# Kernel optimization log

Measured on AMD Instinct MI355X. Metric: run time of the kernel, lower is better.

The kernel has to match this reference:

```python
"""Hybrid streaming-encoder trunk: DEPTH layers of a Griffin-style parallel-branch block.

Each layer:
  mixer sub-layer : adaLN-modulated pre-RMSNorm -> ONE combined input projection whose columns
                    are partitioned into [stick-breaking q | k | v | conv B | conv C | conv x | gate_A | gate_B]
                    branch A: stick-breaking attention (QK-norm, no softmax, no positional encoding,
                              strictly causal, 128-query blocks over the causal key prefix)
                    branch B: short gated convolution y = B * causal_dwconv3(C * x)
                    each branch projected to D_MODEL, merged by per-channel sigmoid gates,
                    then one output projection, adaLN-gated residual add
  channel sub-layer: adaLN-modulated pre-RMSNorm -> SwiGLU FFN -> adaLN-gated residual add

Inputs : x (BATCH, SEQ, D_MODEL) float32, c (BATCH, D_MODEL) float32, per-layer weights stacked on a
         leading DEPTH axis.
Output : (BATCH, SEQ, D_MODEL)
"""
import math
import jax, jax.numpy as jnp
from jax import lax
import numpy as np

D_MODEL = 1024
BATCH = 4
SEQ = 4096
DEPTH = 2

Q_BLOCK = 128
SB_HEADS = 16
SB_HEAD_DIM = D_MODEL // SB_HEADS
SB_WIDTH = SB_HEADS * SB_HEAD_DIM
CONV_WIDTH = D_MODEL
CONV_K = 3
N_BRANCH = 2
FFN_HIDDEN = -(-8 * D_MODEL // (3 * 256)) * 256
IN_WIDTH = 3 * SB_WIDTH + 3 * CONV_WIDTH + N_BRANCH * D_MODEL
EPS = 1e-6


def rmsnorm(x, g):
    xf = x.astype(jnp.float32)
    y = xf * lax.rsqrt(jnp.mean(xf * xf, axis=-1, keepdims=True) + EPS)
    return (y * g.astype(jnp.float32)).astype(x.dtype)


def stick_breaking_attention(q, k, v):
    """q, k, v: (B, S, H, Dh). Strictly causal stick-breaking attention.
    A[t,s] = sigmoid(z_ts) * prod_{s<j<t} (1 - sigmoid(z_tj)),  z = q.k / sqrt(Dh), s < t.
    Returns (B, S, H*Dh)."""
    b, s_len, h, dh = q.shape
    qh = jnp.transpose(q, (0, 2, 1, 3)).astype(jnp.float32)
    kh = jnp.transpose(k, (0, 2, 1, 3)).astype(jnp.float32)
    vh = jnp.transpose(v, (0, 2, 1, 3)).astype(jnp.float32)
    inv_sqrt = 1.0 / math.sqrt(dh)
    outs = []
    for i in range(s_len // Q_BLOCK):
        t0 = i * Q_BLOCK
        n_keys = t0 + Q_BLOCK
        qb = qh[:, :, t0:t0 + Q_BLOCK]
        kp = kh[:, :, :n_keys]
        vp = vh[:, :, :n_keys]
        z = jnp.einsum('bhqd,bhkd->bhqk', qb, kp) * inv_sqrt
        t_idx = t0 + jnp.arange(Q_BLOCK)[:, None]
        s_idx = jnp.arange(n_keys)[None, :]
        mask = s_idx < t_idx
        log_not = jnp.where(mask, jax.nn.log_sigmoid(-z), 0.0)
        excl = lax.cumsum(log_not, axis=3, reverse=True) - log_not
        log_a = jax.nn.log_sigmoid(z) + excl
        a = jnp.where(mask, jnp.exp(log_a), 0.0)
        outs.append(jnp.einsum('bhqk,bhkd->bhqd', a, vp))
    o = jnp.concatenate(outs, axis=2)
    o = jnp.transpose(o, (0, 2, 1, 3)).reshape(b, s_len, h * dh)
    return o.astype(q.dtype)


def causal_dwconv(x, w):
    """x: (B, S, C), w: (CONV_K, C). Causal (left-padded) depthwise convolution."""
    ch = x.shape[-1]
    return lax.conv_general_dilated(
        x, w[:, None, :].astype(x.dtype), window_strides=(1,),
        padding=[(CONV_K - 1, 0)], dimension_numbers=('NWC', 'WIO', 'NWC'),
        feature_group_count=ch)


def setup_inputs(seed: int = 0) -> dict:
    key = jax.random.key(seed)
    ks = jax.random.split(key, 18)
    f32 = jnp.float32

    def nrm(k, shape, fan_in):
        return jax.random.normal(k, shape, f32) * (fan_in ** -0.5)

    def gain(k, shape):
        return 1.0 + 0.02 * jax.random.normal(k, shape, f32)

    return {
        "x": jax.random.normal(ks[0], (BATCH, SEQ, D_MODEL), f32),
        "c": jax.random.normal(ks[1], (BATCH, D_MODEL), f32),
        "ada_w": nrm(ks[2], (DEPTH, D_MODEL, 6 * D_MODEL), D_MODEL),
        "ada_b": 0.02 * jax.random.normal(ks[3], (DEPTH, 6 * D_MODEL), f32),
        "ln1_g": gain(ks[4], (DEPTH, D_MODEL)),
        "w_in": nrm(ks[5], (DEPTH, D_MODEL, IN_WIDTH), D_MODEL),
        "q_norm_g": gain(ks[6], (DEPTH, SB_HEAD_DIM)),
        "k_norm_g": gain(ks[7], (DEPTH, SB_HEAD_DIM)),
        "conv_w": nrm(ks[8], (DEPTH, CONV_K, CONV_WIDTH), CONV_K),
        "w_branch_a": nrm(ks[9], (DEPTH, SB_WIDTH, D_MODEL), SB_WIDTH),
        "w_branch_b": nrm(ks[10], (DEPTH, CONV_WIDTH, D_MODEL), CONV_WIDTH),
        "w_out": nrm(ks[11], (DEPTH, D_MODEL, D_MODEL), D_MODEL),
        "ln2_g": gain(ks[12], (DEPTH, D_MODEL)),
        "w_ffn_gate": nrm(ks[13], (DEPTH, D_MODEL, FFN_HIDDEN), D_MODEL),
        "w_ffn_up": nrm(ks[14], (DEPTH, D_MODEL, FFN_HIDDEN), D_MODEL),
        "w_ffn_down": nrm(ks[15], (DEPTH, FFN_HIDDEN, D_MODEL), FFN_HIDDEN),
    }


def reference(x, c, ada_w, ada_b, ln1_g, w_in, q_norm_g, k_norm_g, conv_w,
              w_branch_a, w_branch_b, w_out, ln2_g, w_ffn_gate, w_ffn_up, w_ffn_down):
    b, s_len, d = x.shape
    split_at = np.cumsum([SB_WIDTH, SB_WIDTH, SB_WIDTH,
                          CONV_WIDTH, CONV_WIDTH, CONV_WIDTH, D_MODEL])
    c_act = jax.nn.silu(c)
    for l in range(DEPTH):
        mod = c_act @ ada_w[l] + ada_b[l]
        sh1, sc1, g1, sh2, sc2, g2 = [m[:, None, :] for m in jnp.split(mod, 6, axis=-1)]

        h = rmsnorm(x, ln1_g[l]) * (1.0 + sc1) + sh1
        p = h @ w_in[l]
        q, k, v, cb, cc, cx, ga, gb = jnp.split(p, split_at, axis=-1)
        q = rmsnorm(q.reshape(b, s_len, SB_HEADS, SB_HEAD_DIM), q_norm_g[l])
        k = rmsnorm(k.reshape(b, s_len, SB_HEADS, SB_HEAD_DIM), k_norm_g[l])
        v = v.reshape(b, s_len, SB_HEADS, SB_HEAD_DIM)
        y_a = stick_breaking_attention(q, k, v)
        y_b = cb * causal_dwconv(cc * cx, conv_w[l])
        merged = (jax.nn.sigmoid(ga) * (y_a @ w_branch_a[l])
                  + jax.nn.sigmoid(gb) * (y_b @ w_branch_b[l]))
        x = x + g1 * (merged @ w_out[l])

        h = rmsnorm(x, ln2_g[l]) * (1.0 + sc2) + sh2
        f = (jax.nn.silu(h @ w_ffn_gate[l]) * (h @ w_ffn_up[l])) @ w_ffn_down[l]
        x = x + g2 * f
    return x
```

## Files before the change

kernel.hip:

```cpp
#include <hip/hip_runtime.h>
#include <hip/hip_cooperative_groups.h>
#include <cstdio>
#include <cstdint>
namespace cg = cooperative_groups;
#ifndef PROBE_SYNCS
#define PROBE_SYNCS 0
#endif
#ifndef PROBE_NOEXIT
#define PROBE_NOEXIT 0
#endif
#ifndef PROBE_DUPGEMM
#define PROBE_DUPGEMM 0
#endif

#define LAS __attribute__((address_space(3)))
typedef unsigned short bf16_t;
typedef short bf16x8 __attribute__((ext_vector_type(8)));
typedef short s16x4 __attribute__((ext_vector_type(4)));
typedef float f32x4 __attribute__((ext_vector_type(4)));
typedef float f32x16 __attribute__((ext_vector_type(16)));
typedef unsigned u32x4 __attribute__((ext_vector_type(4)));
typedef unsigned u32x2 __attribute__((ext_vector_type(2)));
typedef float f32x2_t __attribute__((ext_vector_type(2)));
typedef __bf16 bf16x2_t __attribute__((ext_vector_type(2)));

constexpr int D = 1024, NB = 4, SEQ = 4096, M = NB * SEQ, NH = 16, HD = 64, FF = 2816, INW = 8192, DEPTH = 2;
constexpr float EPS = 1e-6f;
constexpr float LOG2E = 1.4426950408889634f;
constexpr float C2 = 0.125f * LOG2E;
constexpr int NWAVES = 8, NTHREADS = 512;

constexpr size_t MiB = 1u << 20;
constexpr size_t WS_CTL = 0, CTL_BYTES = 256 * 1024;
constexpr size_t WS_W = 1 * MiB;
constexpr size_t W_IN = 0, W_A = 16 * MiB, W_B = 18 * MiB, W_O = 20 * MiB, W_GU = 22 * MiB, W_D = 33 * MiB, W_LAYER = 38 * MiB + 512 * 1024;
constexpr size_t WS_ACT = 78 * MiB;
constexpr size_t REG = 32 * MiB;
constexpr size_t R_H = WS_ACT, R_A = WS_ACT + REG, R_B = WS_ACT + 2 * REG, R_C = WS_ACT + 3 * REG, R_D = WS_ACT + 4 * REG, WS_END = WS_ACT + 5 * REG;
static_assert(WS_W + 2 * W_LAYER <= WS_ACT, "weights");
static_assert((size_t)M * FF * 2 <= 3 * REG, "ffn hidden fits R_A..R_C");

__device__ __forceinline__ unsigned cvt_pk(float lo, float hi) { f32x2_t v = {lo, hi}; bf16x2_t b = __builtin_convertvector(v, bf16x2_t); return __builtin_bit_cast(unsigned, b); }
__device__ __forceinline__ float bf_lo(unsigned u) { return __uint_as_float(u << 16); }
__device__ __forceinline__ float bf_hi(unsigned u) { return __uint_as_float(u & 0xffff0000u); }
__device__ __forceinline__ float shx(float v, int o, int lane) { return __int_as_float(__builtin_amdgcn_ds_bpermute((lane ^ o) << 2, __float_as_int(v))); }
__device__ __forceinline__ float wave_sum(float v, int lane) {
#pragma unroll
    for (int o = 1; o < 64; o <<= 1) v += shx(v, o, lane);
    return v;
}
__device__ __forceinline__ int lane_id_opaque() { int l; asm volatile("v_mbcnt_lo_u32_b32 %0, -1, 0\n\tv_mbcnt_hi_u32_b32 %0, -1, %0" : "=v"(l)); return l; }
__device__ __forceinline__ float fast_exp2(float x) { return __builtin_amdgcn_exp2f(x); }
__device__ __forceinline__ float fast_log2(float x) { return __builtin_amdgcn_logf(x); }
__device__ __forceinline__ float fast_rcp(float x) { return __builtin_amdgcn_rcpf(x); }
__device__ __forceinline__ float sigmoidf_(float x) { return fast_rcp(1.0f + fast_exp2(-x * LOG2E)); }

namespace pg8 {
constexpr int BM = 256, BK = 64, HALF = 128, HTB = HALF * BK * 2, STAGE_BYTES = 8 * HTB, NXCD = 8, WGM = 8;
__host__ __device__ __forceinline__ int lds_byte(int r, int c) { const int st = (r >> 4) * 2 + (c >> 5), rr = r & 15, cc = c & 31, ob = rr * 64 + cc * 2; return st * 1024 + (ob ^ (((ob >> 9) & 1) << 5)); }
__host__ __device__ __forceinline__ void stage_rc(int b, int& R, int& C) { const int st = b / 1024, sb = b % 1024, swz = sb ^ (((sb >> 9) & 1) << 5); R = (st >> 1) * 16 + swz / 64; C = (st & 1) * 32 + (swz % 64) / 2; }

struct Unit { const char* A; const char* B; int pm, pn, kind; };

struct TileOrder {
    int nM, nN, nwg;
    __device__ __forceinline__ void init(int Mr, int N) { nM = Mr / BM; nN = N / BM; nwg = nM * nN; }
    __device__ __forceinline__ void map(int wgid, int& pm, int& pn) const {
        { const int q = nwg / NXCD, r = nwg % NXCD, xcd = wgid % NXCD, off = wgid / NXCD; wgid = (xcd < r ? xcd * (q + 1) : r * (q + 1) + (xcd - r) * q) + off; }
        const int nig = WGM * nN, gid = wgid / nig, fm = gid * WGM, gsz = (nM - fm) < WGM ? (nM - fm) : WGM;
        pm = fm + ((wgid % nig) % gsz); pn = (wgid % nig) / gsz;
    }
};
struct SchedPlain {
    TileOrder T; int G, c; const char* A; const char* B; size_t tstep;
    __device__ __forceinline__ bool next(int i, Unit& u) const {
        const long L = (long)i * G + c; if (L >= T.nwg) return false;
        T.map((int)L, u.pm, u.pn); u.A = A + (size_t)u.pm * tstep; u.B = B + (size_t)u.pn * tstep; u.kind = 0; return true;
    }
};
struct SchedBranch {
    TileOrder T; int G, c; const char* ws; const char* wl; size_t tstep;
    __device__ __forceinline__ bool next(int i, Unit& u) const {
        const long L = (long)(i >> 2) * G + c; if (L >= T.nwg) return false;
        T.map((int)L, u.pm, u.pn); const int sub = i & 3; u.kind = sub;
        const size_t oa = (sub == 1) ? R_B : ((sub == 3) ? R_A : R_H);
        const size_t ob = (sub == 0) ? (W_IN + (size_t)6144 * D * 2) : (sub == 1) ? W_A : (sub == 2) ? (W_IN + (size_t)7168 * D * 2) : W_B;
        u.A = ws + oa + (size_t)u.pm * tstep; u.B = wl + ob + (size_t)u.pn * tstep; return true;
    }
};

template <class Epi, class Sched>
__device__ __forceinline__ void gemm_phase(LAS unsigned char* lds, const int K, const Sched& S, const Epi& E, const int wid) {
    const int lane = lane_id_opaque(), tid = wid * 64 + lane, wr = wid >> 2, wc = wid & 3, fr = lane & 15, fq = lane >> 4;
    const int nt = K / BK;
    unsigned voff[2];
#pragma unroll
    for (int i = 0; i < 2; ++i) { int R, C; stage_rc(tid * 16 + i * 8192, R, C); voff[i] = (unsigned)(R * K + C) * 2u; }
    const size_t kstep = (size_t)(BK * 2);
    const size_t hstep = (size_t)HALF * K * 2;
    const unsigned ldsw = (unsigned)wid * 1024u;
    const int aoff = lds_byte(wr * 64 + fr, fq * 8), boff = lds_byte(wc * 32 + fr, fq * 8);
#define PG8_SA(b, h) (((b) * 2 + (h)) * HTB)
#define PG8_SB(b, h) ((4 + (b) * 2 + (h)) * HTB)
#define PG8_STAGE(bufoff, gbase) do { _Pragma("unroll") for (int _i = 0; _i < 2; ++_i) \
        __builtin_amdgcn_global_load_lds((const unsigned*)((const char*)(gbase) + voff[_i]), (LAS unsigned*)(lds + (bufoff) + ldsw + _i * 8192), 16, 0, 0); } while (0)
#define PG8_LDA(dst, b, h) do { _Pragma("unroll") for (int m = 0; m < 4; ++m) _Pragma("unroll") for (int k = 0; k < 2; ++k) dst[m][k] = *(const LAS bf16x8*)(lds + PG8_SA(b, h) + aoff + m * 2048 + k * 1024); } while (0)
#define PG8_LDB(dst, b, h) do { _Pragma("unroll") for (int n = 0; n < 2; ++n) _Pragma("unroll") for (int k = 0; k < 2; ++k) dst[n][k] = *(const LAS bf16x8*)(lds + PG8_SB(b, h) + boff + n * 2048 + k * 1024); } while (0)
#define PG8_MMA(ai, bj, At, Bt) do { __builtin_amdgcn_s_setprio(1); _Pragma("unroll") for (int m = 0; m < 4; ++m) _Pragma("unroll") for (int n = 0; n < 2; ++n) _Pragma("unroll") for (int k = 0; k < 2; ++k) \
        acc[ai][bj][m][n] = __builtin_amdgcn_mfma_f32_16x16x32_bf16(Bt[n][k], At[m][k], acc[ai][bj][m][n], 0, 0, 0); __builtin_amdgcn_s_setprio(0); } while (0)
#define PG8_WAIT_V(n) asm volatile("s_waitcnt vmcnt(" #n ")" ::: "memory")
#define PG8_WAIT_L(n) asm volatile("s_waitcnt lgkmcnt(" #n ")" ::: "memory")
#define PG8_BAR __builtin_amdgcn_s_barrier()
#define PG8_SCHED __builtin_amdgcn_sched_barrier(0)
    Unit cur, nxt; int ui = 0;
    if (!S.next(0, cur)) return;
    f32x4 acc[2][2][4][2];
#pragma unroll
    for (int a = 0; a < 2; ++a)
#pragma unroll
        for (int b = 0; b < 2; ++b)
#pragma unroll
            for (int m = 0; m < 4; ++m)
#pragma unroll
                for (int n = 0; n < 2; ++n) acc[a][b][m][n] = (f32x4){0.f, 0.f, 0.f, 0.f};
    bf16x8 At[4][2], B0[2][2], B1[2][2];
    const char* cA = cur.A; const char* cB = cur.B;
    PG8_STAGE(PG8_SB(0, 0), cB); PG8_STAGE(PG8_SB(0, 1), cB + hstep); PG8_STAGE(PG8_SA(0, 0), cA); PG8_STAGE(PG8_SA(0, 1), cA + hstep);
    if (wr == 1) PG8_BAR;
    PG8_WAIT_V(2); PG8_BAR;
    PG8_STAGE(PG8_SB(1, 0), cB + kstep); PG8_STAGE(PG8_SA(1, 0), cA + kstep); PG8_STAGE(PG8_SB(1, 1), cB + hstep + kstep);
    PG8_WAIT_V(6); PG8_BAR;
    for (;;) {
        const bool has_next = S.next(ui + 1, nxt);
        const char* nA = has_next ? nxt.A : cA; const char* nB = has_next ? nxt.B : cB;
        for (int t = 0; t < nt; t += 2) {
            const bool last = (t == nt - 2);
            const char* a1 = cA + (size_t)(t + 1) * kstep;
            const char* a2 = last ? nA : cA + (size_t)(t + 2) * kstep; const char* b2 = last ? nB : cB + (size_t)(t + 2) * kstep;
            const char* a3 = a2 + kstep; const char* b3 = b2 + kstep;
            PG8_LDB(B0, 0, 0); PG8_LDB(B1, 0, 1); PG8_SCHED; PG8_LDA(At, 0, 0); PG8_STAGE(PG8_SA(1, 1), a1 + hstep);
            PG8_WAIT_V(8); PG8_WAIT_L(0); PG8_BAR; PG8_MMA(0, 0, At, B0); PG8_MMA(0, 1, At, B1); PG8_BAR; PG8_SCHED;
            PG8_LDA(At, 0, 1); PG8_STAGE(PG8_SB(0, 0), b2); PG8_STAGE(PG8_SB(0, 1), b2 + hstep); PG8_STAGE(PG8_SA(0, 0), a2);
            PG8_WAIT_V(8); PG8_WAIT_L(0); PG8_BAR; PG8_MMA(1, 0, At, B0); PG8_MMA(1, 1, At, B1); PG8_BAR; PG8_SCHED;
            PG8_LDB(B0, 1, 0); PG8_LDB(B1, 1, 1); PG8_SCHED; PG8_LDA(At, 1, 0); PG8_STAGE(PG8_SA(0, 1), a2 + hstep);
            PG8_WAIT_V(8); PG8_WAIT_L(0); PG8_BAR; PG8_MMA(0, 0, At, B0); PG8_MMA(0, 1, At, B1); PG8_BAR; PG8_SCHED;
            PG8_LDA(At, 1, 1); PG8_STAGE(PG8_SB(1, 0), b3); PG8_STAGE(PG8_SB(1, 1), b3 + hstep); PG8_STAGE(PG8_SA(1, 0), a3);
            PG8_WAIT_V(8); PG8_WAIT_L(0); PG8_BAR; PG8_MMA(1, 0, At, B0); PG8_MMA(1, 1, At, B1); PG8_BAR; PG8_SCHED;
        }
        if (wr == 0) PG8_BAR;
        { const int l2 = lane_id_opaque(); E(acc, cur, wr, wc, l2 & 15, l2 >> 4); }
        if (!has_next) break;
#pragma unroll
        for (int a = 0; a < 2; ++a)
#pragma unroll
            for (int b = 0; b < 2; ++b)
#pragma unroll
                for (int m = 0; m < 4; ++m)
#pragma unroll
                    for (int n = 0; n < 2; ++n) acc[a][b][m][n] = (f32x4){0.f, 0.f, 0.f, 0.f};
        cur = nxt; cA = nA; cB = nB; ++ui;
        if (wr == 1) PG8_BAR;
    }
    PG8_WAIT_V(0);
    PG8_BAR;
#undef PG8_SA
#undef PG8_SB
#undef PG8_STAGE
#undef PG8_LDA
#undef PG8_LDB
#undef PG8_MMA
#undef PG8_WAIT_V
#undef PG8_WAIT_L
#undef PG8_BAR
#undef PG8_SCHED
}

__device__ __forceinline__ u32x4 pack8(const f32x4& a, const f32x4& b) { u32x4 w; w.x = cvt_pk(a[0], a[1]); w.y = cvt_pk(a[2], a[3]); w.z = cvt_pk(b[0], b[1]); w.w = cvt_pk(b[2], b[3]); return w; }

struct EpiRegions {
    bf16_t* base;
    __device__ __forceinline__ void operator()(const f32x4 (&acc)[2][2][4][2], const Unit& u, int wr, int wc, int fr, int fq) const {
        bf16_t* dst = base + (size_t)(u.pn >> 2) * ((size_t)M * D);
        const int col = (u.pn & 3) * 256 + wc * 64 + fq * 8, row0 = u.pm * BM + wr * 64 + fr;
#pragma unroll
        for (int ai = 0; ai < 2; ++ai)
#pragma unroll
            for (int m = 0; m < 4; ++m) { bf16_t* rp = dst + (size_t)(row0 + ai * HALF + m * 16) * D + col;
#pragma unroll
                for (int bj = 0; bj < 2; ++bj) *(u32x4*)(rp + bj * 32) = pack8(acc[ai][bj][m][0], acc[ai][bj][m][1]); }
    }
};
struct EpiQKV {
    bf16_t* q; bf16_t* k; bf16_t* vt; const float* gq; const float* gk;
    __device__ __forceinline__ void operator()(const f32x4 (&acc)[2][2][4][2], const Unit& u, int wr, int wc, int fr, int fq) const {
        const int region = u.pn >> 2, head = (u.pn & 3) * 4 + wc, row0 = u.pm * BM + wr * 64 + fr;
        if (region == 2) {
            const int b = row0 >> 12;
            bf16_t* vb = vt + ((size_t)(b * NH + head) * HD) * SEQ;
#pragma unroll
            for (int ai = 0; ai < 2; ++ai)
#pragma unroll
                for (int m = 0; m < 4; ++m) { const int s = (row0 + ai * HALF + m * 16) & (SEQ - 1);
#pragma unroll
                    for (int bj = 0; bj < 2; ++bj)
#pragma unroll
                        for (int n = 0; n < 2; ++n)
#pragma unroll
                            for (int j = 0; j < 4; ++j) { const int d = bj * 32 + fq * 8 + n * 4 + j; const unsigned w = cvt_pk(acc[ai][bj][m][n][j], 0.f);
                                vb[(size_t)d * SEQ + s] = (bf16_t)(w & 0xffffu); } }
        } else {
            const float* g = region == 0 ? gq : gk; const float sc = region == 0 ? C2 : 1.0f;
            bf16_t* dst = region == 0 ? q : k;
            f32x4 gv[2][2];
#pragma unroll
            for (int bj = 0; bj < 2; ++bj)
#pragma unroll
                for (int n = 0; n < 2; ++n) gv[bj][n] = *(const f32x4*)(g + bj * 32 + fq * 8 + n * 4) * sc;
            const int col = head * 64 + fq * 8;
#pragma unroll
            for (int ai = 0; ai < 2; ++ai)
#pragma unroll
                for (int m = 0; m < 4; ++m) {
                    float ss = 0.f;
#pragma unroll
                    for (int bj = 0; bj < 2; ++bj)
#pragma unroll
                        for (int n = 0; n < 2; ++n) { const f32x4 x = acc[ai][bj][m][n]; ss += (x[0] * x[0] + x[1] * x[1]) + (x[2] * x[2] + x[3] * x[3]); }
                    ss += shx(ss, 16, fr + 16 * fq); ss += shx(ss, 32, fr + 16 * fq);
                    const float r = 1.0f / sqrtf(ss * (1.0f / 64.0f) + EPS);
                    bf16_t* rp = dst + (size_t)(row0 + ai * HALF + m * 16) * D + col;
#pragma unroll
                    for (int bj = 0; bj < 2; ++bj) { const f32x4 a = acc[ai][bj][m][0] * r * gv[bj][0], b2 = acc[ai][bj][m][1] * r * gv[bj][1]; *(u32x4*)(rp + bj * 32) = pack8(a, b2); }
                }
        }
    }
};
struct EpiBranch {
    bf16_t* S1; bf16_t* TM;
    __device__ __forceinline__ void operator()(const f32x4 (&acc)[2][2][4][2], const Unit& u, int wr, int wc, int fr, int fq) const {
        const int col = u.pn * 256 + wc * 64 + fq * 8, row0 = u.pm * BM + wr * 64 + fr, kind = u.kind;
#pragma unroll
        for (int ai = 0; ai < 2; ++ai)
#pragma unroll
            for (int m = 0; m < 4; ++m) { const size_t off = (size_t)(row0 + ai * HALF + m * 16) * D + col;
#pragma unroll
                for (int bj = 0; bj < 2; ++bj) {
                    f32x4 a = acc[ai][bj][m][0], b = acc[ai][bj][m][1];
                    if (kind == 0 || kind == 2) {
#pragma unroll
                        for (int j = 0; j < 4; ++j) { a[j] = sigmoidf_(a[j]); b[j] = sigmoidf_(b[j]); }
                        *(u32x4*)(S1 + off + bj * 32) = pack8(a, b);
                    } else {
                        const u32x4 g = *(const u32x4*)(S1 + off + bj * 32);
                        a[0] *= bf_lo(g.x); a[1] *= bf_hi(g.x); a[2] *= bf_lo(g.y); a[3] *= bf_hi(g.y);
                        b[0] *= bf_lo(g.z); b[1] *= bf_hi(g.z); b[2] *= bf_lo(g.w); b[3] *= bf_hi(g.w);
                        if (kind == 3) { const u32x4 t = *(const u32x4*)(TM + off + bj * 32);
                            a[0] += bf_lo(t.x); a[1] += bf_hi(t.x); a[2] += bf_lo(t.y); a[3] += bf_hi(t.y);
                            b[0] += bf_lo(t.z); b[1] += bf_hi(t.z); b[2] += bf_lo(t.w); b[3] += bf_hi(t.w); }
                        *(u32x4*)(TM + off + bj * 32) = pack8(a, b);
                    }
                } }
    }
};
struct EpiResid {
    const float* xin; float* xout; const float* gmod;
    __device__ __forceinline__ void operator()(const f32x4 (&acc)[2][2][4][2], const Unit& u, int wr, int wc, int fr, int fq) const {
        const int col = u.pn * 256 + wc * 64 + fq * 8, row0 = u.pm * BM + wr * 64 + fr, b = row0 >> 12;
        f32x4 gv[2][2];
#pragma unroll
        for (int bj = 0; bj < 2; ++bj)
#pragma unroll
            for (int n = 0; n < 2; ++n) gv[bj][n] = *(const f32x4*)(gmod + b * 6144 + col + bj * 32 + n * 4);
#pragma unroll
        for (int ai = 0; ai < 2; ++ai)
#pragma unroll
            for (int m = 0; m < 4; ++m) { const size_t off = (size_t)(row0 + ai * HALF + m * 16) * D + col;
#pragma unroll
                for (int bj = 0; bj < 2; ++bj)
#pragma unroll
                    for (int n = 0; n < 2; ++n) { const f32x4 xo = *(const f32x4*)(xin + off + bj * 32 + n * 4); *(f32x4*)(xout + off + bj * 32 + n * 4) = xo + gv[bj][n] * acc[ai][bj][m][n]; } }
    }
};
struct EpiGU {
    bf16_t* f;
    __device__ __forceinline__ void operator()(const f32x4 (&acc)[2][2][4][2], const Unit& u, int wr, int wc, int fr, int fq) const {
        const int col = u.pn * 128 + wc * 32 + fq * 8, row0 = u.pm * BM + wr * 64 + fr;
#pragma unroll
        for (int ai = 0; ai < 2; ++ai)
#pragma unroll
            for (int m = 0; m < 4; ++m) {
                f32x4 o[2];
#pragma unroll
                for (int n = 0; n < 2; ++n)
#pragma unroll
                    for (int j = 0; j < 4; ++j) { const float gt = acc[ai][0][m][n][j]; o[n][j] = gt * sigmoidf_(gt) * acc[ai][1][m][n][j]; }
                *(u32x4*)(f + (size_t)(row0 + ai * HALF + m * 16) * FF + col) = pack8(o[0], o[1]);
            }
    }
};
}

#define LDS_WAIT() asm volatile("s_waitcnt lgkmcnt(0)" ::: "memory")
__device__ __forceinline__ void transpose_item(const float* W, int N, int K, int n0, bf16_t* WT, int a0, int k0, LAS float* scr, int lane) {
#pragma unroll 8
    for (int i = 0; i < 32; ++i) { const int kk = 2 * i + (lane >> 5); scr[kk * 33 + (lane & 31)] = W[(size_t)(k0 + kk) * N + n0 + (lane & 31)]; }
    LDS_WAIT(); asm volatile("" ::: "memory");
    const int c = lane & 7;
#pragma unroll
    for (int j = 0; j < 4; ++j) { const int s = (lane >> 3) + 8 * j; const int lo = 8 * ((s >> 2) & 3) + 4 * (s >> 4) + (s & 3);
        const LAS float* sp = scr + (8 * c) * 33 + lo;
        u32x4 o; o.x = cvt_pk(sp[0 * 33], sp[1 * 33]); o.y = cvt_pk(sp[2 * 33], sp[3 * 33]); o.z = cvt_pk(sp[4 * 33], sp[5 * 33]); o.w = cvt_pk(sp[6 * 33], sp[7 * 33]);
        *(u32x4*)(WT + (size_t)(a0 + s) * K + k0 + 8 * c) = o; }
    LDS_WAIT(); asm volatile("" ::: "memory");
}

struct Params { const float* in[16]; float* out; unsigned char* ws; };

__device__ __forceinline__ void phase0(const Params& p, LAS unsigned char* lds, int gw, int NGW, int wave, int lane) {
    LAS float* scr = (LAS float*)(lds + wave * 16384);
    constexpr int I_IN = 256 * 16, I_SQ = 32 * 16, I_GU = 176 * 16, I_D = 32 * 44, I_LAYER = I_IN + 3 * I_SQ + I_GU + I_D;
    constexpr int I_MOD = 2 * 32 * 24;
    for (int it = gw; it < I_MOD; it += NGW) {
        const int l = it / (32 * 24), r = it % (32 * 24), kc = r / 24, nb = r % 24;
        const float* aw = p.in[2] + (size_t)l * D * 6144 + (size_t)(kc * 32) * 6144 + nb * 256 + lane * 4;
        const float* c = p.in[1];
        f32x4 a[4];
#pragma unroll
        for (int b = 0; b < 4; ++b) a[b] = (f32x4){0.f, 0.f, 0.f, 0.f};
#pragma unroll 8
        for (int k = 0; k < 32; ++k) { const f32x4 w = *(const f32x4*)(aw + (size_t)k * 6144);
#pragma unroll
            for (int b = 0; b < 4; ++b) { const float cv = c[b * D + kc * 32 + k]; const float sv = cv * sigmoidf_(cv); a[b] += w * sv; } }
        float* mp = (float*)(p.ws + R_D) + ((size_t)(l * 32 + kc) * 4) * 6144 + nb * 256 + lane * 4;
#pragma unroll
        for (int b = 0; b < 4; ++b) *(f32x4*)(mp + (size_t)b * 6144) = a[b];
    }
    for (int it = gw; it < DEPTH * I_LAYER; it += NGW) {
        const int l = it / I_LAYER; int r = it % I_LAYER;
        unsigned char* wl = p.ws + WS_W + (size_t)l * W_LAYER;
        if (r < I_IN) { const int kb = r / 256, g = r % 256; const int pn = g >> 3, bj = (g >> 2) & 1, wc = g & 3;
            transpose_item(p.in[5] + (size_t)l * D * INW, INW, D, 256 * pn + 64 * wc + 32 * bj, (bf16_t*)(wl + W_IN), 32 * g, 64 * kb, scr, lane); continue; }
        r -= I_IN;
        if (r < 3 * I_SQ) { const int which = r / I_SQ; r %= I_SQ; const int kb = r / 32, g = r % 32; const int pn = g >> 3, bj = (g >> 2) & 1, wc = g & 3;
            const float* src = p.in[9 + which] + (size_t)l * D * D; bf16_t* dst = (bf16_t*)(wl + (which == 0 ? W_A : which == 1 ? W_B : W_O));
            transpose_item(src, D, D, 256 * pn + 64 * wc + 32 * bj, dst, 32 * g, 64 * kb, scr, lane); continue; }
        r -= 3 * I_SQ;
        if (r < I_GU) { const int kb = r / 176, g = r % 176; const int pn = g >> 3, bj = (g >> 2) & 1, wc = g & 3;
            const float* src = p.in[bj ? 14 : 13] + (size_t)l * D * FF;
            transpose_item(src, FF, D, 128 * pn + 32 * wc, (bf16_t*)(wl + W_GU), 32 * g, 64 * kb, scr, lane); continue; }
        r -= I_GU;
        { const int kb = r / 32, g = r % 32; const int pn = g >> 3, bj = (g >> 2) & 1, wc = g & 3;
            transpose_item(p.in[15] + (size_t)l * FF * D, D, FF, 256 * pn + 64 * wc + 32 * bj, (bf16_t*)(wl + W_D), 32 * g, 64 * kb, scr, lane); }
    }
}

__device__ __forceinline__ void norm_phase(const float* x, const float* g, const float* modl, int sh_off, int sc_off, bf16_t* h, int gw, int NGW) {
    const int lane = lane_id_opaque();
    for (int m = gw; m < M; m += NGW) {
        const int b = m >> 12;
        const f32x4* xr = (const f32x4*)(x + (size_t)m * D) + lane;
        f32x4 v[4]; float s = 0.f;
#pragma unroll
        for (int j = 0; j < 4; ++j) { v[j] = xr[64 * j]; s += (v[j][0] * v[j][0] + v[j][1] * v[j][1]) + (v[j][2] * v[j][2] + v[j][3] * v[j][3]); }
        const float r = 1.0f / sqrtf(wave_sum(s, lane) * (1.0f / D) + EPS);
        u32x2* o8 = (u32x2*)(h + (size_t)m * D) + lane;
#pragma unroll
        for (int j = 0; j < 4; ++j) { const int col = 4 * (64 * j + lane);
            const f32x4 gg = *(const f32x4*)(g + col), sc = *(const f32x4*)(modl + b * 6144 + sc_off + col), sh = *(const f32x4*)(modl + b * 6144 + sh_off + col);
            const f32x4 y = (v[j] * r * gg) * (sc + 1.0f) + sh;
            u32x2 w; w.x = cvt_pk(y[0], y[1]); w.y = cvt_pk(y[2], y[3]); o8[64 * j] = w; }
    }
}

__device__ __forceinline__ void conv_phase(bf16_t* cb, const bf16_t* cc, const bf16_t* cx, const float* cw, int gt0, int NT) {
    const int gt = gt0 + lane_id_opaque();
    for (int it = gt; it < (M / 16) * (D / 8); it += NT) {
        const int c8 = it & 127, run = it >> 7, t0 = run * 16, ch = c8 * 8;
        float w0[8], w1[8], w2[8];
#pragma unroll
        for (int i = 0; i < 8; ++i) { w0[i] = cw[ch + i]; w1[i] = cw[D + ch + i]; w2[i] = cw[2 * D + ch + i]; }
        float um2[8], um1[8];
#pragma unroll
        for (int i = 0; i < 8; ++i) { um2[i] = 0.f; um1[i] = 0.f; }
        if ((t0 & (SEQ - 1)) != 0) {
            const u32x4 a2 = *(const u32x4*)(cc + (size_t)(t0 - 2) * D + ch), b2 = *(const u32x4*)(cx + (size_t)(t0 - 2) * D + ch);
            const u32x4 a1 = *(const u32x4*)(cc + (size_t)(t0 - 1) * D + ch), b1 = *(const u32x4*)(cx + (size_t)(t0 - 1) * D + ch);
#pragma unroll
            for (int i = 0; i < 4; ++i) { um2[2 * i] = bf_lo(a2[i]) * bf_lo(b2[i]); um2[2 * i + 1] = bf_hi(a2[i]) * bf_hi(b2[i]);
                um1[2 * i] = bf_lo(a1[i]) * bf_lo(b1[i]); um1[2 * i + 1] = bf_hi(a1[i]) * bf_hi(b1[i]); }
        }
#pragma unroll 4
        for (int t = 0; t < 16; ++t) {
            const size_t off = (size_t)(t0 + t) * D + ch;
            const u32x4 a = *(const u32x4*)(cc + off), b = *(const u32x4*)(cx + off), e = *(const u32x4*)(cb + off);
            float u[8], y[8];
#pragma unroll
            for (int i = 0; i < 4; ++i) { u[2 * i] = bf_lo(a[i]) * bf_lo(b[i]); u[2 * i + 1] = bf_hi(a[i]) * bf_hi(b[i]); }
#pragma unroll
            for (int i = 0; i < 4; ++i) {
                y[2 * i] = bf_lo(e[i]) * (w0[2 * i] * um2[2 * i] + w1[2 * i] * um1[2 * i] + w2[2 * i] * u[2 * i]);
                y[2 * i + 1] = bf_hi(e[i]) * (w0[2 * i + 1] * um2[2 * i + 1] + w1[2 * i + 1] * um1[2 * i + 1] + w2[2 * i + 1] * u[2 * i + 1]); }
            u32x4 o; o.x = cvt_pk(y[0], y[1]); o.y = cvt_pk(y[2], y[3]); o.z = cvt_pk(y[4], y[5]); o.w = cvt_pk(y[6], y[7]);
            *(u32x4*)(cb + off) = o;
#pragma unroll
            for (int i = 0; i < 8; ++i) { um2[i] = um1[i]; um1[i] = u[i]; }
        }
    }
}

#define MFMA32(a, b, c) __builtin_amdgcn_mfma_f32_32x32x16_bf16((a), (b), (c), 0, 0, 0)
constexpr float SB_EXIT = PROBE_NOEXIT ? -3.0e38f : -200.0f;
__device__ __forceinline__ void attn_task(bf16_t* QO, const bf16_t* Kp, const bf16_t* VT, int b, int h, int qblk, int lane) {
    const int n = lane & 31, hh = lane >> 5, t0 = qblk * 32;
    bf16_t* qrow = QO + (size_t)(b * SEQ + t0 + n) * D + h * HD;
    bf16x8 qf[4];
#pragma unroll
    for (int kk = 0; kk < 4; ++kk) qf[kk] = *(const bf16x8*)(qrow + kk * 16 + hh * 8);
    f32x16 o0, o1;
#pragma unroll
    for (int r = 0; r < 16; ++r) { o0[r] = 0.f; o1[r] = 0.f; }
    float carry = 0.f;
    const bf16_t* kbase = Kp + (size_t)(b * SEQ + n) * D + h * HD + hh * 8;
    const bf16_t* vbase = VT + ((size_t)(b * NH + h) * HD + n) * SEQ + 4 * hh;
    bf16x8 kf[4];
#pragma unroll
    for (int kk = 0; kk < 4; ++kk) kf[kk] = *(const bf16x8*)(kbase + (size_t)t0 * D + kk * 16);
    for (int kb = qblk; kb >= 0; --kb) {
        const int j0 = kb * 32;
        s16x4 vf[2][2][2];
#pragma unroll
        for (int mb = 0; mb < 2; ++mb)
#pragma unroll
            for (int s = 0; s < 2; ++s)
#pragma unroll
                for (int hf = 0; hf < 2; ++hf) vf[mb][s][hf] = *(const s16x4*)(vbase + (size_t)mb * 32 * SEQ + j0 + 16 * s + 8 * hf);
        f32x16 sa;
#pragma unroll
        for (int r = 0; r < 16; ++r) sa[r] = 0.f;
#pragma unroll
        for (int kk = 0; kk < 4; ++kk) sa = MFMA32(kf[kk], qf[kk], sa);
        if (kb > 0) {
#pragma unroll
            for (int kk = 0; kk < 4; ++kk) kf[kk] = *(const bf16x8*)(kbase + (size_t)(j0 - 32) * D + kk * 16);
        }
        float lb[16], la[16];
        const bool diag = (kb == qblk);
#pragma unroll
        for (int r = 0; r < 16; ++r) {
            const float z = sa[r];
            const float e = fast_exp2(-fabsf(z));
            const float sp = fmaxf(z, 0.f) + fast_log2(1.0f + e);
            float l = -sp;
            if (diag) { const int ki = (r & 3) + 8 * (r >> 2) + 4 * hh; if (ki >= n) l = 0.f; }
            lb[r] = l; la[r] = z - sp;
        }
        float g[4], pg[4];
#pragma unroll
        for (int q = 0; q < 4; ++q) g[q] = (lb[4 * q] + lb[4 * q + 1]) + (lb[4 * q + 2] + lb[4 * q + 3]);
#pragma unroll
        for (int q = 0; q < 4; ++q) pg[q] = shx(g[q], 32, lane);
        float so = 0.f, sp_e = 0.f;
        float a[16];
#pragma unroll
        for (int q = 3; q >= 0; --q) {
            const float base = carry + so + sp_e + (hh == 0 ? pg[q] : 0.f);
            const float e3 = base, e2 = e3 + lb[4 * q + 3], e1 = e2 + lb[4 * q + 2], e0 = e1 + lb[4 * q + 1];
            a[4 * q + 3] = fast_exp2(la[4 * q + 3] + e3); a[4 * q + 2] = fast_exp2(la[4 * q + 2] + e2);
            a[4 * q + 1] = fast_exp2(la[4 * q + 1] + e1); a[4 * q + 0] = fast_exp2(la[4 * q + 0] + e0);
            so += g[q]; sp_e += pg[q];
        }
        carry += so + sp_e;
        if (diag) {
#pragma unroll
            for (int r = 0; r < 16; ++r) { const int ki = (r & 3) + 8 * (r >> 2) + 4 * hh; if (ki >= n) a[r] = 0.f; }
        }
#pragma unroll
        for (int s = 0; s < 2; ++s) {
            u32x4 pw; pw.x = cvt_pk(a[8 * s + 0], a[8 * s + 1]); pw.y = cvt_pk(a[8 * s + 2], a[8 * s + 3]); pw.z = cvt_pk(a[8 * s + 4], a[8 * s + 5]); pw.w = cvt_pk(a[8 * s + 6], a[8 * s + 7]);
            const bf16x8 pf = __builtin_bit_cast(bf16x8, pw);
            const bf16x8 v0 = __builtin_shufflevector(vf[0][s][0], vf[0][s][1], 0, 1, 2, 3, 4, 5, 6, 7);
            const bf16x8 v1 = __builtin_shufflevector(vf[1][s][0], vf[1][s][1], 0, 1, 2, 3, 4, 5, 6, 7);
            o0 = MFMA32(v0, pf, o0); o1 = MFMA32(v1, pf, o1);
        }
        if (!__any(carry > SB_EXIT)) break;
    }
#pragma unroll
    for (int q = 0; q < 4; ++q) {
        u32x2 w0, w1; w0.x = cvt_pk(o0[4 * q], o0[4 * q + 1]); w0.y = cvt_pk(o0[4 * q + 2], o0[4 * q + 3]); w1.x = cvt_pk(o1[4 * q], o1[4 * q + 1]); w1.y = cvt_pk(o1[4 * q + 2], o1[4 * q + 3]);
        *(u32x2*)(qrow + 8 * q + 4 * hh) = w0; *(u32x2*)(qrow + 32 + 8 * q + 4 * hh) = w1;
    }
}
__device__ __forceinline__ void attn_phase(bf16_t* QO, const bf16_t* Kp, const bf16_t* VT, int gw, int NGW) {
    const int lane = lane_id_opaque();
    constexpr int NQB = SEQ / 32, NTASK = NB * NH * NQB;
    int i = 0;
    for (int tau = gw; tau < NTASK; tau += NGW, ++i) {
        const int bh = tau / NQB, qr = tau % NQB, qblk = (i & 1) ? (NQB - 1 - qr) : qr;
        attn_task(QO, Kp, VT, bh / NH, bh % NH, qblk, lane);
    }
}


#define XB_TMO      128
#define XB_XCNT(j)  (256  + 64 * (j))
#define XB_XSUB(j)  (1280 + 64 * (j))
#define XB_XGEN(j)  (2304 + 64 * (j))
#define XB_TOP      3328
#define XB_TOPGEN   3392
#define XCD_BAR_WORDS 3456
#define XB_SPIN_CAP (1u << 18)
__device__ __forceinline__ unsigned xb_ld(unsigned* p)              { return __hip_atomic_load(p, __ATOMIC_RELAXED, __HIP_MEMORY_SCOPE_AGENT); }
__device__ __forceinline__ unsigned xb_add(unsigned* p, unsigned v) { return __hip_atomic_fetch_add(p, v, __ATOMIC_RELAXED, __HIP_MEMORY_SCOPE_AGENT); }
__device__ __forceinline__ unsigned xb_xcc_id() { return (unsigned)__builtin_amdgcn_s_getreg((3 << 11) | 20) & 0xFu; }
#define XB_SPIN(cond, bar) do { unsigned _sp = 0; while (cond) { __builtin_amdgcn_s_sleep(1); \
    if ((++_sp & 255u) == 0u) { if (xb_ld(&(bar)[XB_TMO])) break; if (_sp > XB_SPIN_CAP) { atomicAdd(&(bar)[XB_TMO], 1u); break; } } } } while (0)
struct XcdBarrier { unsigned* bar; unsigned x; volatile LAS unsigned* st; };
__device__ __forceinline__ XcdBarrier xcd_barrier_post(unsigned* bar, volatile LAS unsigned* st, int tid) {
    XcdBarrier b; b.bar = bar; b.x = xb_xcc_id(); b.st = st;
    if (tid == 0) (void)xb_add(&bar[XB_XCNT(b.x)], 1u);
    return b;
}
__device__ __forceinline__ void xcd_barrier_complete(unsigned* bar, unsigned x, unsigned& nloc, unsigned& nx) {
    const unsigned G = gridDim.x * gridDim.y * gridDim.z;
    unsigned sum, cnt, mine, sp = 0u;
    for (;;) {
        sum = 0u; cnt = 0u; mine = 0u;
#pragma unroll
        for (unsigned j = 0; j < 16; ++j) { const unsigned c = xb_ld(&bar[XB_XCNT(j)]); sum += c; cnt += (c > 0u) ? 1u : 0u; mine = (j == x) ? c : mine; }
        if (sum == G) break;
        __builtin_amdgcn_s_sleep(1);
        if ((++sp & 255u) == 0u) { if (xb_ld(&bar[XB_TMO])) break; if (sp > XB_SPIN_CAP) { atomicAdd(&bar[XB_TMO], 1u); break; } }
    }
    nloc = mine > 0u ? mine : 1u; nx = cnt > 0u ? cnt : 1u;
}
__device__ __forceinline__ void xcd_barrier(const XcdBarrier& b, bool leader) {
    asm volatile("s_waitcnt vmcnt(0)" ::: "memory");
    __syncthreads();
    if (leader) {
        unsigned* bar = b.bar;
        __builtin_amdgcn_s_waitcnt(0);
        unsigned nloc = b.st[0], nx = b.st[1];
        if (nloc == 0u) { xcd_barrier_complete(bar, b.x, nloc, nx); b.st[0] = nloc; b.st[1] = nx; }
        const unsigned old = xb_add(&bar[XB_XSUB(b.x)], 1u);
        const unsigned gen = old / nloc;
        if (old + 1u == (gen + 1u) * nloc) {
            __builtin_amdgcn_fence(__ATOMIC_RELEASE, "agent");
            asm volatile("s_waitcnt vmcnt(0)" ::: "memory");
            const unsigned og = xb_add(&bar[XB_TOP], 1u);
            const unsigned tg = og / nx;
            if (og + 1u == (tg + 1u) * nx) xb_add(&bar[XB_TOPGEN], 1u);
            else XB_SPIN(xb_ld(&bar[XB_TOPGEN]) == tg, bar);
            __builtin_amdgcn_fence(__ATOMIC_ACQUIRE, "agent");
            xb_add(&bar[XB_XGEN(b.x)], 1u);
            asm volatile("s_waitcnt vmcnt(0)" ::: "memory");
        } else {
            XB_SPIN(xb_ld(&bar[XB_XGEN(b.x)]) == gen, bar);
            __builtin_amdgcn_fence(__ATOMIC_ACQUIRE, "agent");
            asm volatile("s_waitcnt vmcnt(0)" ::: "memory");
        }
    }
    __syncthreads();
}

constexpr int LDS_BYTES = 131072 + 1024;
__global__ void __launch_bounds__(NTHREADS, 2) fwd_kernel(Params p) {
    extern __shared__ __attribute__((aligned(16))) unsigned char lds_raw[];
    LAS unsigned char* lds = (LAS unsigned char*)lds_raw;
    cg::grid_group grid = cg::this_grid();
#define CG_SYNC() do { asm volatile("s_waitcnt vmcnt(0)" ::: "memory"); grid.sync(); __builtin_amdgcn_fence(__ATOMIC_ACQUIRE, "agent"); asm volatile("s_waitcnt vmcnt(0)" ::: "memory"); } while (0)
#define GRID_SYNC() xcd_barrier(xb, leader)
    const int tid0 = threadIdx.x, wave = __builtin_amdgcn_readfirstlane(tid0 >> 6);
    const int G = gridDim.x, bx = blockIdx.x;
    const int gw = bx * NWAVES + wave, NGW = G * NWAVES, NT = G * NTHREADS;
    unsigned char* ws = p.ws;
    float* mod = (float*)(ws + WS_CTL);
    bf16_t* Rh = (bf16_t*)(ws + R_H); bf16_t* Ra = (bf16_t*)(ws + R_A); bf16_t* Rb = (bf16_t*)(ws + R_B); bf16_t* Rc = (bf16_t*)(ws + R_C); bf16_t* Rd = (bf16_t*)(ws + R_D);

    unsigned* barw = (unsigned*)(ws + WS_CTL + 200 * 1024);
    volatile LAS unsigned* bst = (volatile LAS unsigned*)(lds + 131072);
    const bool leader = (wave == 0) && (lane_id_opaque() == 0);
    if (leader) { bst[0] = 0u; bst[1] = 0u; }
    if (bx == 0) { const int t = wave * 64 + lane_id_opaque(); for (int i = t; i < XCD_BAR_WORDS; i += NTHREADS) barw[i] = 0u; }
    phase0(p, lds, gw, NGW, wave, lane_id_opaque());
    CG_SYNC();
    const XcdBarrier xb = xcd_barrier_post(barw, bst, leader ? 0 : 1);
#pragma unroll 1
    for (int i = 0; i < PROBE_SYNCS; ++i) GRID_SYNC();
    {
        const int gt = bx * NTHREADS + wave * 64 + lane_id_opaque();
        for (int it = gt; it < 2 * 4 * 1536; it += NT) {
            const int l = it / 6144, r = it % 6144, b = r / 1536, n4 = r % 1536;
            f32x4 a = *(const f32x4*)(p.in[3] + l * 6144 + n4 * 4);
            const float* mp = (const float*)(ws + R_D) + ((size_t)(l * 32) * 4 + b) * 6144 + n4 * 4;
#pragma unroll 8
            for (int kc = 0; kc < 32; ++kc) a += *(const f32x4*)(mp + (size_t)kc * 4 * 6144);
            *(f32x4*)(mod + (size_t)(l * 4 + b) * 6144 + n4 * 4) = a;
        }
    }
    GRID_SYNC();

#pragma unroll 1
    for (int l = 0; l < DEPTH; ++l) {
        const float* modl = mod + (size_t)l * 4 * 6144;
        const unsigned char* wl = ws + WS_W + (size_t)l * W_LAYER;
        const float* xin = (l == 0) ? p.in[0] : p.out;
        norm_phase(xin, p.in[4] + l * D, modl, 0, 1024, Rh, gw, NGW);
        GRID_SYNC();
        { pg8::SchedPlain S; S.T.init(M, 3072); S.G = G; S.c = bx; S.A = (const char*)Rh; S.B = (const char*)(wl + W_IN) + (size_t)3072 * D * 2; S.tstep = (size_t)256 * D * 2;
          pg8::EpiRegions E{Ra};
          pg8::gemm_phase(lds, D, S, E, wave);
          if (PROBE_DUPGEMM) pg8::gemm_phase(lds, D, S, E, wave); }
        GRID_SYNC();
        conv_phase(Ra, Rb, Rc, p.in[8] + (size_t)l * 3 * D, bx * NTHREADS + wave * 64, NT);
        GRID_SYNC();
        { pg8::SchedPlain S; S.T.init(M, 3072); S.G = G; S.c = bx; S.A = (const char*)Rh; S.B = (const char*)(wl + W_IN); S.tstep = (size_t)256 * D * 2;
          pg8::EpiQKV E{Rb, Rc, Rd, p.in[6] + l * HD, p.in[7] + l * HD};
          pg8::gemm_phase(lds, D, S, E, wave); }
        GRID_SYNC();
        attn_phase(Rb, Rc, Rd, gw, NGW);
        GRID_SYNC();
        { pg8::SchedBranch S; S.T.init(M, D); S.G = G; S.c = bx; S.ws = (const char*)ws; S.wl = (const char*)wl; S.tstep = (size_t)256 * D * 2;
          pg8::EpiBranch E{Rd, Rc};
          pg8::gemm_phase(lds, D, S, E, wave); }
        GRID_SYNC();
        { pg8::SchedPlain S; S.T.init(M, D); S.G = G; S.c = bx; S.A = (const char*)Rc; S.B = (const char*)(wl + W_O); S.tstep = (size_t)256 * D * 2;
          pg8::EpiResid E{xin, p.out, modl + 2048};
          pg8::gemm_phase(lds, D, S, E, wave); }
        GRID_SYNC();
        norm_phase(p.out, p.in[12] + l * D, modl, 3072, 4096, Rh, gw, NGW);
        GRID_SYNC();
        { pg8::SchedPlain S; S.T.init(M, 2 * FF); S.G = G; S.c = bx; S.A = (const char*)Rh; S.B = (const char*)(wl + W_GU); S.tstep = (size_t)256 * D * 2;
          pg8::EpiGU E{Ra};
          pg8::gemm_phase(lds, D, S, E, wave);
          if (PROBE_DUPGEMM) pg8::gemm_phase(lds, D, S, E, wave); }
        GRID_SYNC();
        { pg8::SchedPlain S; S.T.init(M, D); S.G = G; S.c = bx; S.A = (const char*)Ra; S.B = (const char*)(wl + W_D); S.tstep = (size_t)256 * FF * 2;
          pg8::EpiResid E{p.out, p.out, modl + 5120};
          pg8::gemm_phase(lds, FF, S, E, wave); }
        if (l + 1 < DEPTH) GRID_SYNC();
    }
}

extern "C" void kernel_launch(void* const* d_in, const int* in_sizes, int n_in, void* d_out, int out_size, void* d_ws, size_t ws_size, hipStream_t stream) {
    static int grid_blocks = 0;
    if (grid_blocks == 0) {
        if (n_in != 16 || out_size != M * D || ws_size < WS_END) { fprintf(stderr, "kernel_launch: unexpected shapes (n_in %d out %d ws %zu need %zu)\n", n_in, out_size, ws_size, (size_t)WS_END); grid_blocks = -1; return; }
        int dev = 0, cus = 0, per_cu = 0;
        hipGetDevice(&dev);
        hipDeviceGetAttribute(&cus, hipDeviceAttributeMultiprocessorCount, dev);
        hipFuncSetAttribute((const void*)fwd_kernel, hipFuncAttributeMaxDynamicSharedMemorySize, LDS_BYTES);
        hipOccupancyMaxActiveBlocksPerMultiprocessor(&per_cu, (const void*)fwd_kernel, NTHREADS, LDS_BYTES);
        (void)hipGetLastError();
        if (per_cu < 1) { fprintf(stderr, "kernel_launch: occupancy query says %d blocks per CU\n", per_cu); per_cu = 1; }
        grid_blocks = cus;
    }
    if (grid_blocks < 0) return;
    Params p{};
    for (int i = 0; i < 16; ++i) p.in[i] = (const float*)d_in[i];
    p.out = (float*)d_out; p.ws = (unsigned char*)d_ws;
    void* args[] = {&p};
    hipError_t e = hipLaunchCooperativeKernel((const void*)fwd_kernel, dim3(grid_blocks), dim3(NTHREADS), args, LDS_BYTES, stream);
    if (e != hipSuccess) fprintf(stderr, "cooperative launch failed: %s (grid %d)\n", hipGetErrorString(e), grid_blocks);
}
```

Baseline: 1.897 ms.

## Compute stick-breaking weights in linear domain and peel diagonal attention step

Rewrites the stick-breaking attention inner loop to work with products of (1 - sigmoid) in the linear domain: one exp2 and one reciprocal per score replace the exp2/log2 softplus plus a second exp2 on log-space sums. The early-exit test now compares the running product against a tiny threshold, and the diagonal block is peeled into a templated step so the causal masking is removed from off-diagonal iterations. The grid-sync macro now applies the acquire fence on one wave followed by a block barrier. Several PROBE duplicate-phase macros are added, all off by default. The risk is float underflow and precision loss in the running product versus the log-space form.

```diff
diff --git a/kernel.hip b/kernel.hip
--- a/kernel.hip
+++ b/kernel.hip
@@ -5,6 +5,15 @@
 namespace cg = cooperative_groups;
 #ifndef PROBE_SYNCS
 #define PROBE_SYNCS 0
+#endif
+#ifndef PROBE_DUPP0
+#define PROBE_DUPP0 0
+#endif
+#ifndef PROBE_DUP46
+#define PROBE_DUP46 0
+#endif
+#ifndef PROBE_DUPNORM
+#define PROBE_DUPNORM 0
 #endif
 #ifndef PROBE_NOEXIT
 #define PROBE_NOEXIT 0
@@ -409,84 +418,81 @@
 }
 
 #define MFMA32(a, b, c) __builtin_amdgcn_mfma_f32_32x32x16_bf16((a), (b), (c), 0, 0, 0)
-constexpr float SB_EXIT = PROBE_NOEXIT ? -3.0e38f : -200.0f;
+constexpr float SB_EXIT = PROBE_NOEXIT ? -1.0f : 1.0e-37f;
+__device__ __forceinline__ float vmin_(float a, float b) { float r; asm("v_min_f32_e32 %0, %1, %2" : "=v"(r) : "v"(a), "v"(b)); return r; }
+struct AttnState { f32x16 o0, o1; float P; bf16x8 kf[4]; };
+template <bool DIAG>
+__device__ __forceinline__ void attn_step(AttnState& st, const bf16x8 (&qf)[4], const bf16_t* kbase, const bf16_t* vbase, int j0, bool more, int n, int hh, int lane) {
+    s16x4 vf[2][2][2];
+#pragma unroll
+    for (int mb = 0; mb < 2; ++mb)
+#pragma unroll
+        for (int s = 0; s < 2; ++s)
+#pragma unroll
+            for (int hf = 0; hf < 2; ++hf) vf[mb][s][hf] = *(const s16x4*)(vbase + (size_t)mb * 32 * SEQ + j0 + 16 * s + 8 * hf);
+    f32x16 sa;
+#pragma unroll
+    for (int r = 0; r < 16; ++r) sa[r] = 0.f;
+#pragma unroll
+    for (int kk = 0; kk < 4; ++kk) sa = MFMA32(st.kf[kk], qf[kk], sa);
+    if (more) {
+#pragma unroll
+        for (int kk = 0; kk < 4; ++kk) st.kf[kk] = *(const bf16x8*)(kbase + (size_t)(j0 - 32) * D + kk * 16);
+    }
+    float om[16], be[16];
+#pragma unroll
+    for (int r = 0; r < 16; ++r) {
+        const float e = fast_exp2(vmin_(sa[r], 80.0f));
+        float o = fast_rcp(1.0f + e), b = e * o;
+        if (DIAG) { const int ki = (r & 3) + 8 * (r >> 2) + 4 * hh; if (ki >= n) { o = 1.0f; b = 0.f; } }
+        om[r] = o; be[r] = b;
+    }
+    float g[4], pg[4];
+#pragma unroll
+    for (int q = 0; q < 4; ++q) g[q] = (om[4 * q] * om[4 * q + 1]) * (om[4 * q + 2] * om[4 * q + 3]);
+#pragma unroll
+    for (int q = 0; q < 4; ++q) pg[q] = shx(g[q], 32, lane);
+    float run = st.P;
+    float a[16];
+#pragma unroll
+    for (int q = 3; q >= 0; --q) {
+        const float c3 = (hh == 0) ? run * pg[q] : run;
+        const float c2 = c3 * om[4 * q + 3], c1 = c2 * om[4 * q + 2], c0 = c1 * om[4 * q + 1];
+        a[4 * q + 3] = be[4 * q + 3] * c3; a[4 * q + 2] = be[4 * q + 2] * c2; a[4 * q + 1] = be[4 * q + 1] * c1; a[4 * q] = be[4 * q] * c0;
+        run *= g[q] * pg[q];
+    }
+    st.P = run;
+#pragma unroll
+    for (int s = 0; s < 2; ++s) {
+        u32x4 pw; pw.x = cvt_pk(a[8 * s + 0], a[8 * s + 1]); pw.y = cvt_pk(a[8 * s + 2], a[8 * s + 3]); pw.z = cvt_pk(a[8 * s + 4], a[8 * s + 5]); pw.w = cvt_pk(a[8 * s + 6], a[8 * s + 7]);
+        const bf16x8 pf = __builtin_bit_cast(bf16x8, pw);
+        const bf16x8 v0 = __builtin_shufflevector(vf[0][s][0], vf[0][s][1], 0, 1, 2, 3, 4, 5, 6, 7);
+        const bf16x8 v1 = __builtin_shufflevector(vf[1][s][0], vf[1][s][1], 0, 1, 2, 3, 4, 5, 6, 7);
+        st.o0 = MFMA32(v0, pf, st.o0); st.o1 = MFMA32(v1, pf, st.o1);
+    }
+}
 __device__ __forceinline__ void attn_task(bf16_t* QO, const bf16_t* Kp, const bf16_t* VT, int b, int h, int qblk, int lane) {
     const int n = lane & 31, hh = lane >> 5, t0 = qblk * 32;
     bf16_t* qrow = QO + (size_t)(b * SEQ + t0 + n) * D + h * HD;
     bf16x8 qf[4];
 #pragma unroll
     for (int kk = 0; kk < 4; ++kk) qf[kk] = *(const bf16x8*)(qrow + kk * 16 + hh * 8);
-    f32x16 o0, o1;
-#pragma unroll
-    for (int r = 0; r < 16; ++r) { o0[r] = 0.f; o1[r] = 0.f; }
-    float carry = 0.f;
+    AttnState st;
+#pragma unroll
+    for (int r = 0; r < 16; ++r) { st.o0[r] = 0.f; st.o1[r] = 0.f; }
+    st.P = 1.0f;
     const bf16_t* kbase = Kp + (size_t)(b * SEQ + n) * D + h * HD + hh * 8;
     const bf16_t* vbase = VT + ((size_t)(b * NH + h) * HD + n) * SEQ + 4 * hh;
-    bf16x8 kf[4];
-#pragma unroll
-    for (int kk = 0; kk < 4; ++kk) kf[kk] = *(const bf16x8*)(kbase + (size_t)t0 * D + kk * 16);
-    for (int kb = qblk; kb >= 0; --kb) {
-        const int j0 = kb * 32;
-        s16x4 vf[2][2][2];
-#pragma unroll
-        for (int mb = 0; mb < 2; ++mb)
-#pragma unroll
-            for (int s = 0; s < 2; ++s)
-#pragma unroll
-                for (int hf = 0; hf < 2; ++hf) vf[mb][s][hf] = *(const s16x4*)(vbase + (size_t)mb * 32 * SEQ + j0 + 16 * s + 8 * hf);
-        f32x16 sa;
-#pragma unroll
-        for (int r = 0; r < 16; ++r) sa[r] = 0.f;
-#pragma unroll
-        for (int kk = 0; kk < 4; ++kk) sa = MFMA32(kf[kk], qf[kk], sa);
-        if (kb > 0) {
-#pragma unroll
-            for (int kk = 0; kk < 4; ++kk) kf[kk] = *(const bf16x8*)(kbase + (size_t)(j0 - 32) * D + kk * 16);
-        }
-        float lb[16], la[16];
-        const bool diag = (kb == qblk);
-#pragma unroll
-        for (int r = 0; r < 16; ++r) {
-            const float z = sa[r];
-            const float e = fast_exp2(-fabsf(z));
-            const float sp = fmaxf(z, 0.f) + fast_log2(1.0f + e);
-            float l = -sp;
-            if (diag) { const int ki = (r & 3) + 8 * (r >> 2) + 4 * hh; if (ki >= n) l = 0.f; }
-            lb[r] = l; la[r] = z - sp;
-        }
-        float g[4], pg[4];
-#pragma unroll
-        for (int q = 0; q < 4; ++q) g[q] = (lb[4 * q] + lb[4 * q + 1]) + (lb[4 * q + 2] + lb[4 * q + 3]);
-#pragma unroll
-        for (int q = 0; q < 4; ++q) pg[q] = shx(g[q], 32, lane);
-        float so = 0.f, sp_e = 0.f;
-        float a[16];
-#pragma unroll
-        for (int q = 3; q >= 0; --q) {
-            const float base = carry + so + sp_e + (hh == 0 ? pg[q] : 0.f);
-            const float e3 = base, e2 = e3 + lb[4 * q + 3], e1 = e2 + lb[4 * q + 2], e0 = e1 + lb[4 * q + 1];
-            a[4 * q + 3] = fast_exp2(la[4 * q + 3] + e3); a[4 * q + 2] = fast_exp2(la[4 * q + 2] + e2);
-            a[4 * q + 1] = fast_exp2(la[4 * q + 1] + e1); a[4 * q + 0] = fast_exp2(la[4 * q + 0] + e0);
-            so += g[q]; sp_e += pg[q];
-        }
-        carry += so + sp_e;
-        if (diag) {
-#pragma unroll
-            for (int r = 0; r < 16; ++r) { const int ki = (r & 3) + 8 * (r >> 2) + 4 * hh; if (ki >= n) a[r] = 0.f; }
-        }
-#pragma unroll
-        for (int s = 0; s < 2; ++s) {
-            u32x4 pw; pw.x = cvt_pk(a[8 * s + 0], a[8 * s + 1]); pw.y = cvt_pk(a[8 * s + 2], a[8 * s + 3]); pw.z = cvt_pk(a[8 * s + 4], a[8 * s + 5]); pw.w = cvt_pk(a[8 * s + 6], a[8 * s + 7]);
-            const bf16x8 pf = __builtin_bit_cast(bf16x8, pw);
-            const bf16x8 v0 = __builtin_shufflevector(vf[0][s][0], vf[0][s][1], 0, 1, 2, 3, 4, 5, 6, 7);
-            const bf16x8 v1 = __builtin_shufflevector(vf[1][s][0], vf[1][s][1], 0, 1, 2, 3, 4, 5, 6, 7);
-            o0 = MFMA32(v0, pf, o0); o1 = MFMA32(v1, pf, o1);
-        }
-        if (!__any(carry > SB_EXIT)) break;
+#pragma unroll
+    for (int kk = 0; kk < 4; ++kk) st.kf[kk] = *(const bf16x8*)(kbase + (size_t)t0 * D + kk * 16);
+    attn_step<true>(st, qf, kbase, vbase, t0, qblk > 0, n, hh, lane);
+    for (int kb = qblk - 1; kb >= 0; --kb) {
+        if (!__any(st.P > SB_EXIT)) break;
+        attn_step<false>(st, qf, kbase, vbase, kb * 32, kb > 0, n, hh, lane);
     }
 #pragma unroll
     for (int q = 0; q < 4; ++q) {
-        u32x2 w0, w1; w0.x = cvt_pk(o0[4 * q], o0[4 * q + 1]); w0.y = cvt_pk(o0[4 * q + 2], o0[4 * q + 3]); w1.x = cvt_pk(o1[4 * q], o1[4 * q + 1]); w1.y = cvt_pk(o1[4 * q + 2], o1[4 * q + 3]);
+        u32x2 w0, w1; w0.x = cvt_pk(st.o0[4 * q], st.o0[4 * q + 1]); w0.y = cvt_pk(st.o0[4 * q + 2], st.o0[4 * q + 3]); w1.x = cvt_pk(st.o1[4 * q], st.o1[4 * q + 1]); w1.y = cvt_pk(st.o1[4 * q + 2], st.o1[4 * q + 3]);
         *(u32x2*)(qrow + 8 * q + 4 * hh) = w0; *(u32x2*)(qrow + 32 + 8 * q + 4 * hh) = w1;
     }
 }
@@ -567,7 +573,7 @@
     extern __shared__ __attribute__((aligned(16))) unsigned char lds_raw[];
     LAS unsigned char* lds = (LAS unsigned char*)lds_raw;
     cg::grid_group grid = cg::this_grid();
-#define CG_SYNC() do { asm volatile("s_waitcnt vmcnt(0)" ::: "memory"); grid.sync(); __builtin_amdgcn_fence(__ATOMIC_ACQUIRE, "agent"); asm volatile("s_waitcnt vmcnt(0)" ::: "memory"); } while (0)
+#define CG_SYNC() do { asm volatile("s_waitcnt vmcnt(0)" ::: "memory"); grid.sync(); if (wave == 0) { __builtin_amdgcn_fence(__ATOMIC_ACQUIRE, "agent"); asm volatile("s_waitcnt vmcnt(0)" ::: "memory"); } __syncthreads(); } while (0)
 #define GRID_SYNC() xcd_barrier(xb, leader)
     const int tid0 = threadIdx.x, wave = __builtin_amdgcn_readfirstlane(tid0 >> 6);
     const int G = gridDim.x, bx = blockIdx.x;
@@ -582,6 +588,7 @@
     if (leader) { bst[0] = 0u; bst[1] = 0u; }
     if (bx == 0) { const int t = wave * 64 + lane_id_opaque(); for (int i = t; i < XCD_BAR_WORDS; i += NTHREADS) barw[i] = 0u; }
     phase0(p, lds, gw, NGW, wave, lane_id_opaque());
+    if (PROBE_DUPP0) phase0(p, lds, gw, NGW, wave, lane_id_opaque());
     CG_SYNC();
     const XcdBarrier xb = xcd_barrier_post(barw, bst, leader ? 0 : 1);
 #pragma unroll 1
@@ -605,6 +612,7 @@
         const unsigned char* wl = ws + WS_W + (size_t)l * W_LAYER;
         const float* xin = (l == 0) ? p.in[0] : p.out;
         norm_phase(xin, p.in[4] + l * D, modl, 0, 1024, Rh, gw, NGW);
+        if (PROBE_DUPNORM) norm_phase(xin, p.in[4] + l * D, modl, 0, 1024, Rh, gw, NGW);
         GRID_SYNC();
         { pg8::SchedPlain S; S.T.init(M, 3072); S.G = G; S.c = bx; S.A = (const char*)Rh; S.B = (const char*)(wl + W_IN) + (size_t)3072 * D * 2; S.tstep = (size_t)256 * D * 2;
           pg8::EpiRegions E{Ra};
@@ -615,19 +623,22 @@
         GRID_SYNC();
         { pg8::SchedPlain S; S.T.init(M, 3072); S.G = G; S.c = bx; S.A = (const char*)Rh; S.B = (const char*)(wl + W_IN); S.tstep = (size_t)256 * D * 2;
           pg8::EpiQKV E{Rb, Rc, Rd, p.in[6] + l * HD, p.in[7] + l * HD};
-          pg8::gemm_phase(lds, D, S, E, wave); }
+          pg8::gemm_phase(lds, D, S, E, wave);
+          if (PROBE_DUP46 & 1) pg8::gemm_phase(lds, D, S, E, wave); }
         GRID_SYNC();
         attn_phase(Rb, Rc, Rd, gw, NGW);
         GRID_SYNC();
         { pg8::SchedBranch S; S.T.init(M, D); S.G = G; S.c = bx; S.ws = (const char*)ws; S.wl = (const char*)wl; S.tstep = (size_t)256 * D * 2;
           pg8::EpiBranch E{Rd, Rc};
-          pg8::gemm_phase(lds, D, S, E, wave); }
+          pg8::gemm_phase(lds, D, S, E, wave);
+          if (PROBE_DUP46 & 2) pg8::gemm_phase(lds, D, S, E, wave); }
         GRID_SYNC();
         { pg8::SchedPlain S; S.T.init(M, D); S.G = G; S.c = bx; S.A = (const char*)Rc; S.B = (const char*)(wl + W_O); S.tstep = (size_t)256 * D * 2;
           pg8::EpiResid E{xin, p.out, modl + 2048};
           pg8::gemm_phase(lds, D, S, E, wave); }
         GRID_SYNC();
         norm_phase(p.out, p.in[12] + l * D, modl, 3072, 4096, Rh, gw, NGW);
+        if (PROBE_DUPNORM) norm_phase(p.out, p.in[12] + l * D, modl, 3072, 4096, Rh, gw, NGW);
         GRID_SYNC();
         { pg8::SchedPlain S; S.T.init(M, 2 * FF); S.G = G; S.c = bx; S.A = (const char*)Rh; S.B = (const char*)(wl + W_GU); S.tstep = (size_t)256 * D * 2;
           pg8::EpiGU E{Ra};
```

New measurement: 1.784 ms. -6.0%, faster.
